# Optimization experiments

Hardware: AMD Instinct MI355X
Metric: run time of the kernel (lower is better)

## Reference

```python
import math
import jax
import jax.numpy as jnp
from jax import lax
import numpy as np

D_MODEL = 1024
BATCH = 8
SEQ = 2048
DEPTH = 2

GRID_W = 64
CTX_LEN = 256

NA_HEADS = 8
NA_DIM = 64
NA_W = NA_HEADS * NA_DIM
WIN_R = 8
WIN_C = 16
NA_QCB = 16
NA_KCS = 32

DN_HEADS = 8
DN_DK = 64
DN_DV = 64
DN_KW = DN_HEADS * DN_DK
DN_VW = DN_HEADS * DN_DV
DN_CHUNK = 64

SSD_HEADS = 16
SSD_P = 64
SSD_GROUPS = 2
SSD_N = 128
SSD_DI = SSD_HEADS * SSD_P
SSD_BC = SSD_GROUPS * SSD_N
SSD_XBC = SSD_DI + 2 * SSD_BC
SSD_CHUNK = 64

CONV_W = 5
D_FF = 4 * D_MODEL
ROPE_THETA = 10000.0
EPS = 1e-6

IN_SPLITS = (3 * NA_W, 2 * DN_KW + DN_VW, DN_VW, 2 * DN_HEADS, 2 * DN_HEADS,
             SSD_DI, SSD_XBC, 2 * SSD_HEADS, 3 * D_MODEL)
D_IN = sum(IN_SPLITS)

F32 = jnp.float32


def rms_norm(x, gain):
    xf = x.astype(F32)
    y = xf * lax.rsqrt(jnp.mean(xf * xf, axis=-1, keepdims=True) + EPS)
    return (y * gain.astype(F32)).astype(x.dtype)


def l2_norm(x):
    xf = x.astype(F32)
    return xf * lax.rsqrt(jnp.sum(xf * xf, axis=-1, keepdims=True) + EPS)


def modulate(x, shift, scale):
    return x * (1.0 + scale) + shift


def _flip(t):
    return None if t is None else jnp.flip(t, axis=1)


def dwconv_centred(x, w, b=None):
    y = lax.conv_general_dilated(
        x, w[:, None, :].astype(x.dtype), window_strides=(1,),
        padding=[(CONV_W // 2, CONV_W // 2)],
        dimension_numbers=('NWC', 'WIO', 'NWC'), feature_group_count=x.shape[-1])
    return y if b is None else y + b.astype(y.dtype)


def axial_rope(x):
    seq_len, dh = x.shape[1], x.shape[-1]
    half, quarter = dh // 2, dh // 4
    pos = jnp.arange(seq_len)
    inv_freq = ROPE_THETA ** (-jnp.arange(quarter, dtype=F32) / quarter)

    def rotate(xa, p):
        ang = p.astype(F32)[:, None] * inv_freq
        cos, sin = jnp.cos(ang)[None, :, None, :], jnp.sin(ang)[None, :, None, :]
        x1, x2 = xa[..., :quarter], xa[..., quarter:]
        return jnp.concatenate([x1 * cos - x2 * sin, x1 * sin + x2 * cos], axis=-1)

    return jnp.concatenate([rotate(x[..., :half], pos // GRID_W),
                            rotate(x[..., half:], pos % GRID_W)], axis=-1)


def split_cols(u):
    return jnp.split(u, [int(i) for i in np.cumsum(IN_SPLITS)[:-1]], axis=-1)


def neighbourhood_attention(qkv, qkv_c, q_gain, k_gain, rpb, need_ctx):
    bsz, seq_len, _ = qkv.shape
    ctx_len = qkv_c.shape[1]
    t = qkv.reshape(bsz, seq_len, 3, NA_HEADS, NA_DIM)
    tc = qkv_c.reshape(bsz, ctx_len, 3, NA_HEADS, NA_DIM)
    scale = NA_DIM ** -0.5
    q = rms_norm(t[:, :, 0], q_gain) * scale
    k = rms_norm(t[:, :, 1], k_gain)
    v = t[:, :, 2]
    kc = rms_norm(tc[:, :, 1], k_gain)
    vc = tc[:, :, 2]

    rows = seq_len // GRID_W
    wr = min(WIN_R, rows)
    ncb = GRID_W // NA_QCB
    r = np.arange(rows)
    row_idx = np.clip(r - wr // 2, 0, rows - wr)[:, None] + np.arange(wr)
    qcol = np.arange(ncb)[:, None] * NA_QCB + np.arange(NA_QCB)
    kcol = (np.clip(np.arange(ncb) * NA_QCB - WIN_C // 2, 0, GRID_W - NA_KCS)[:, None]
            + np.arange(NA_KCS))
    wstart = np.clip(qcol - WIN_C // 2, 0, GRID_W - WIN_C)
    col_ok = (kcol[:, None, :] >= wstart[..., None]) & (kcol[:, None, :] < wstart[..., None] + WIN_C)
    dr = row_idx - r[:, None] + (WIN_R - 1)
    dc = np.clip(kcol[:, None, :] - qcol[..., None], 1 - WIN_C, WIN_C - 1) + (WIN_C - 1)
    bias = rpb.astype(F32)[:, dr[None, :, None, :, None], dc[:, None, :, None, :]]
    bias = jnp.where(col_ok[:, None, :, None, :], bias, -jnp.inf)
    bias = jnp.moveaxis(bias, 0, 1)

    q_blocks = jnp.moveaxis(q.reshape(bsz, rows, ncb, NA_QCB, NA_HEADS, NA_DIM), 2, 0)
    k_grid = k.reshape(bsz, rows, GRID_W, NA_HEADS, NA_DIM)
    v_grid = v.reshape(bsz, rows, GRID_W, NA_HEADS, NA_DIM)
    row_idx_j = jnp.asarray(row_idx)
    n_win = wr * NA_KCS

    def query_block(args):
        qb, kcol_b, bias_b = args
        kb = jnp.take(k_grid, kcol_b, axis=2)[:, row_idx_j]
        vb = jnp.take(v_grid, kcol_b, axis=2)[:, row_idx_j].reshape(bsz, rows, n_win, NA_HEADS, NA_DIM)
        s_win = jnp.einsum('brqhd,brwkhd->bhrqwk', qb, kb).astype(F32) + bias_b[None]
        s_ctx = jnp.einsum('brqhd,bmhd->bhrqm', qb, kc).astype(F32)
        s = jnp.concatenate([s_win.reshape(bsz, NA_HEADS, rows, NA_QCB, n_win), s_ctx], axis=-1)
        p = jax.nn.softmax(s, axis=-1).astype(v.dtype)
        return (jnp.einsum('bhrqn,brnhd->brqhd', p[..., :n_win], vb)
                + jnp.einsum('bhrqm,bmhd->brqhd', p[..., n_win:], vc))

    o = lax.map(query_block, (q_blocks, jnp.asarray(kcol), bias))
    y = jnp.moveaxis(o, 0, 2).reshape(bsz, seq_len, NA_W)

    yc = None
    if need_ctx:
        qc = rms_norm(tc[:, :, 0], q_gain) * scale
        pc = jax.nn.softmax(jnp.einsum('bmhd,bnhd->bhmn', qc, kc).astype(F32), axis=-1).astype(vc.dtype)
        yc = jnp.einsum('bhmn,bnhd->bmhd', pc, vc).reshape(bsz, ctx_len, NA_W)
    return y, yc


def gdn_chunked(q, k, v, g, beta, s0, with_output):
    bsz, seq_len, n_h, _ = k.shape
    dv = v.shape[-1]
    cl = DN_CHUNK
    nc = seq_len // cl

    def chunks(t):
        return jnp.swapaxes(t.astype(F32).reshape(bsz, nc, cl, n_h, *t.shape[3:]), 2, 3)

    k, v, g, beta = chunks(k), chunks(v), chunks(g), chunks(beta)
    incl = np.tril(np.ones((cl, cl), dtype=bool))
    strict = np.tril(np.ones((cl, cl), dtype=bool), -1)
    gam = jnp.cumsum(g, axis=-1)
    dec = jnp.exp(jnp.where(incl, gam[..., :, None] - gam[..., None, :], -jnp.inf))
    kb = k * beta[..., None]
    a = jnp.where(strict, jnp.einsum('bnhid,bnhjd->bnhij', kb, k) * dec, 0.0)
    eye = jnp.eye(cl, dtype=F32)
    tmat = lax.linalg.triangular_solve(eye + a, jnp.broadcast_to(eye, a.shape),
                                       left_side=True, lower=True, unit_diagonal=True)
    u = tmat @ (v * beta[..., None])
    w = tmat @ (kb * jnp.exp(gam)[..., None])
    gam_last = gam[..., -1]
    kdec = k * jnp.exp(gam_last[..., None] - gam)[..., None]
    xs = [u, w, kdec, gam_last]
    if with_output:
        q = chunks(q)
        xs += [q * jnp.exp(gam)[..., None], jnp.einsum('bnhid,bnhjd->bnhij', q, k) * dec]

    def step(s, inp):
        v_new = inp[0] - inp[1] @ s
        s_next = s * jnp.exp(inp[3])[..., None, None] + jnp.swapaxes(inp[2], -1, -2) @ v_new
        if with_output:
            return s_next, inp[4] @ s + inp[5] @ v_new
        return s_next, None

    s_fin, o = lax.scan(step, s0.astype(F32), [jnp.moveaxis(t, 1, 0) for t in xs])
    if with_output:
        o = jnp.swapaxes(jnp.moveaxis(o, 0, 1), 2, 3).reshape(bsz, seq_len, n_h, dv)
    return o, s_fin


def _gdn_inputs(qkv_s, b_s, a_s, conv_w, a_log, dt_bias, use_rope, need_q):
    bsz, n, _ = qkv_s.shape
    t = jax.nn.silu(dwconv_centred(qkv_s, conv_w)).astype(F32)
    q, k, v = jnp.split(t, [DN_KW, 2 * DN_KW], axis=-1)
    k = l2_norm(k.reshape(bsz, n, DN_HEADS, DN_DK))
    if use_rope:
        k = axial_rope(k)
    if need_q:
        q = l2_norm(q.reshape(bsz, n, DN_HEADS, DN_DK))
        if use_rope:
            q = axial_rope(q)
        q = q * DN_DK ** -0.5
    else:
        q = None
    v = v.reshape(bsz, n, DN_HEADS, DN_DV)
    beta = jax.nn.sigmoid(b_s.astype(F32)).reshape(bsz, n, 2, DN_HEADS)
    g = -jnp.exp(a_log.astype(F32)) * jax.nn.softplus(
        a_s.astype(F32).reshape(bsz, n, 2, DN_HEADS) + dt_bias.astype(F32))
    return q, k, v, beta, g


def gated_deltanet(qkv, z, b_raw, a_raw, qkv_c, z_c, b_raw_c, a_raw_c,
                   conv_w, a_log, dt_bias, o_gain, need_ctx):
    bsz = qkv.shape[0]
    q, k, v, beta, g = _gdn_inputs(qkv, b_raw, a_raw, conv_w, a_log, dt_bias, True, True)
    qc, kc, vc, betac, gc = _gdn_inputs(qkv_c, b_raw_c, a_raw_c, conv_w, a_log, dt_bias, False, need_ctx)
    s0 = jnp.zeros((bsz, DN_HEADS, DN_DK, DN_DV), F32)
    oc_f, sc_f = gdn_chunked(qc, kc, vc, gc[:, :, 0], betac[:, :, 0], s0, need_ctx)
    oc_b, sc_b = gdn_chunked(_flip(qc), _flip(kc), _flip(vc), _flip(gc[:, :, 1]), _flip(betac[:, :, 1]), s0, need_ctx)
    o_f, _ = gdn_chunked(q, k, v, g[:, :, 0], beta[:, :, 0], sc_f, True)
    o_b, _ = gdn_chunked(_flip(q), _flip(k), _flip(v), _flip(g[:, :, 1]), _flip(beta[:, :, 1]), sc_b, True)

    def gated_out(o, zs):
        n = zs.shape[1]
        zh = zs.astype(F32).reshape(bsz, n, DN_HEADS, DN_DV)
        return (rms_norm(o, o_gain) * jax.nn.silu(zh)).reshape(bsz, n, DN_VW)

    y = gated_out(o_f + _flip(o_b), z)
    yc = gated_out(oc_f + _flip(oc_b), z_c) if need_ctx else None
    return y, yc


def ssd_chunked(xs, dt, a, bm, cm, h0, with_output):
    bsz, seq_len, n_h, hp = xs.shape
    n_g, n_s = bm.shape[2], bm.shape[3]
    n_r = n_h // n_g
    cl = SSD_CHUNK
    nc = seq_len // cl
    x = xs.reshape(bsz, nc, cl, n_g, n_r, hp)
    dtc = dt.reshape(bsz, nc, cl, n_g, n_r)
    bc = bm.reshape(bsz, nc, cl, n_g, n_s)
    lam = jnp.cumsum(dtc * a.reshape(n_g, n_r), axis=2)
    lam_last = lam[:, :, -1]
    st = jnp.einsum('bcjgn,bcjgr,bcjgrp->bcgrpn', bc, jnp.exp(lam_last[:, :, None] - lam) * dtc, x)

    def step(h, inp):
        st_c, dec_c = inp
        h_next = h * jnp.exp(dec_c)[..., None, None] + st_c
        return h_next, (h if with_output else None)

    h_fin, h_prev = lax.scan(step, h0.reshape(bsz, n_g, n_r, hp, n_s),
                             (jnp.moveaxis(st, 1, 0), jnp.moveaxis(lam_last, 1, 0)))
    h_fin = h_fin.reshape(bsz, n_h, hp, n_s)
    if not with_output:
        return None, h_fin
    cc = cm.reshape(bsz, nc, cl, n_g, n_s)
    y_inter = jnp.einsum('bcign,bcigr,bcgrpn->bcigrp', cc, jnp.exp(lam), jnp.moveaxis(h_prev, 0, 1))
# ... rest of the reference not shown
```

## Files before the change

### kernel.hip

```cpp
#include <hip/hip_runtime.h>
#include <hip/hip_cooperative_groups.h>
#include <cstdio>
#include <cstdint>

typedef unsigned short bf16_t;
typedef short bf16x8 __attribute__((ext_vector_type(8)));
typedef short s16x4 __attribute__((ext_vector_type(4)));
typedef float f32x4 __attribute__((ext_vector_type(4)));
#define LDS_AS __attribute__((address_space(3)))

constexpr int TL = 16384;
constexpr int TC = 2048;
constexpr int TT = TL + TC;
constexpr int DM = 1024;
constexpr int UW = 6144;
constexpr int SWD = 64;
constexpr int DIN = 9280;
constexpr int DFF = 4096;
constexpr float EPS = 1e-6f;
constexpr int U_NAQ = 0, U_NAK = 512, U_NAV = 1024;
constexpr int U_DNQ = 1536, U_DNK = 2048, U_DNV = 2560, U_DNZ = 3072;
constexpr int U_SZ = 3584, U_SX = 4608, U_SB = 5632, U_SC = 5888;
constexpr int U_YA = 0, U_YB = 512, U_YC = 1024, U_GATE = 2048, U_M = 5120;

struct Params {
  const float *x, *c, *ctx, *c_ctx, *w_ada, *b_ada, *norm1_g, *norm2_g, *w_in, *na_q_gain, *na_k_gain, *na_rpb,
      *dn_conv_w, *dn_a_log, *dn_dt_bias, *dn_o_gain, *ssd_conv_w, *ssd_conv_b, *ssd_a_log, *ssd_dt_bias, *ssd_d,
      *ssd_o_gain, *w_pa, *w_pb, *w_pc, *w_out, *w_ff1, *w_ff2;
  float* out;
  bf16_t* U;
  float* S;
  bf16_t* P;
  float* XC;
  bf16_t* WT;
  float* MOD;
  float* SS;
  float* ROPE;
  unsigned* BAR;
  unsigned* CTR;
  bf16_t* HB;
  bf16_t* OG0;
  bf16_t* OG1;
};

#define AS4 __attribute__((address_space(4)))
typedef const AS4 Params& PRef;
__device__ __forceinline__ const AS4 Params* p_launder(const AS4 Params* q) { asm volatile("" : "+s"(q)); return q; }

__device__ __forceinline__ int tidx() { int t = threadIdx.x; asm volatile("" : "+v"(t)); return t; }
__device__ __forceinline__ float bf2f(bf16_t v) { return __uint_as_float(((unsigned)v) << 16); }
__device__ __forceinline__ bf16_t f2bf(float f) {
  unsigned u = __float_as_uint(f);
  u += 0x7fffu + ((u >> 16) & 1u);
  return (bf16_t)(u >> 16);
}
__device__ __forceinline__ unsigned pack2(float a, float b) { return (unsigned)f2bf(a) | ((unsigned)f2bf(b) << 16); }
__device__ __forceinline__ float bflo(unsigned w) { return __uint_as_float(w << 16); }
__device__ __forceinline__ float bfhi(unsigned w) { return __uint_as_float(w & 0xffff0000u); }
__device__ __forceinline__ float wave_sum(float v) {
#pragma unroll
  for (int o = 32; o; o >>= 1) v += __shfl_xor(v, o);
  return v;
}
__device__ __forceinline__ float wave_max(float v) {
#pragma unroll
  for (int o = 32; o; o >>= 1) v = fmaxf(v, __shfl_xor(v, o));
  return v;
}
__device__ __forceinline__ float siluf(float v) { return v * __builtin_amdgcn_rcpf(1.f + __expf(-v)); }
__device__ __forceinline__ float sigmoidf_(float v) { return __builtin_amdgcn_rcpf(1.f + __expf(-v)); }
__device__ __forceinline__ float softplusf_(float v) {
  const float u = __expf(fminf(v, 20.f));
  const float sp = u < 0.01f ? u * (1.f - u * (0.5f - u * (1.f / 3.f))) : __logf(1.f + u);
  return v > 20.f ? v : sp;
}

__device__ __forceinline__ const float* xrow_in(PRef p, int layer, int row) {
  if (layer == 0) return row < TL ? p.x + (size_t)row * DM : p.ctx + (size_t)(row - TL) * DM;
  return row < TL ? p.out + (size_t)row * DM : p.XC + (size_t)(row - TL) * DM;
}
__device__ __forceinline__ float* xrow_out(PRef p, int row) {
  return row < TL ? p.out + (size_t)row * DM : p.XC + (size_t)(row - TL) * DM;
// ... 106 lines not shown
}
__device__ __forceinline__ void wconv(const float* src, int sld, int soff, bool win_order, bf16_t* dst, int dld, int rows, int cols, int bid, int nb) {
  const int cpr = cols >> 3, total = rows * cpr;
  for (int i = bid * 256 + tidx(); i < total; i += nb * 256) {
    const int r = i / cpr, c = (i - r * cpr) << 3;
    int sc = c + soff;
    if (win_order) { if (c < 3584) sc = c; else if (c < 6144) sc = c + 32; else { const int o = c - 6144; sc = o < 32 ? 3584 + o : (o < 64 ? 6176 + o - 32 : -1); } }
    uint4 o = make_uint4(0u, 0u, 0u, 0u);
    if (sc >= 0) { const float* sp = src + (size_t)r * sld + sc; o = cvt8(*(const float4*)sp, *(const float4*)(sp + 4)); }
    *(uint4*)(dst + (size_t)r * dld + c) = o;
  }
}
constexpr int WIN_LD = 6272;
constexpr int U_W = 5120;
constexpr int UWR_G = 0, UWR_PA = 3072, UWR_PB = 3584, UWR_PC = 4096, UWR_OUT = 5120;
__device__ __forceinline__ bool tile_next(int i, int bid, int nb, int nMt, int nNt, bool nsplit, int& mt, int& nt) {
  const int xcd = bid & 7, slot = bid >> 3, nslots = nb >> 3;
  const int j = slot + i * nslots;
  if (nsplit) {
    const int nNx = (nNt - xcd + 7) >> 3;
    if (j >= nMt * nNx) return false;
    mt = j / nNx; nt = xcd + 8 * (j % nNx);
  } else {
    const int nMx = (nMt - xcd + 7) >> 3;
    if (j >= nMx * nNt) return false;
    mt = xcd + 8 * (j / nNt); nt = j % nNt;
  }
  return true;
}
#define EPI_IDS const int lane = tidx() & 63, wave = tidx() >> 6, wm = wave >> 1, wn = wave & 1, g = lane >> 4, l15 = lane & 15

__device__ __forceinline__ void phase_pro(PRef p, int bid, int nb) {
  const int tid = tidx(), lane = tid & 63, wave = tid >> 6;
  for (int row = bid * 4 + wave; row < TT; row += nb * 4) {
    const float* xr = xrow_in(p, 0, row);
    float s = 0.f;
#pragma unroll
    for (int i = 0; i < 4; ++i) { const float4 v = *(const float4*)(xr + lane * 4 + 256 * i); s += v.x * v.x + v.y * v.y + v.z * v.z + v.w * v.w; }
    s = wave_sum(s);
    if (lane == 0) { p.SS[row] = s; p.SS[TT + row] = 0.f; p.SS[2 * TT + row] = 0.f; p.SS[3 * TT + row] = 0.f; }
  }
  for (int i = bid * 256 + tid; i < 64 * 16; i += nb * 256) {
    const int pos = i >> 4, fi = i & 15;
    const float inv = __builtin_amdgcn_exp2f(-(float)fi * 0.83048202372184f);
    float ang = (float)pos * inv;
    const float kk = rintf(ang * 0.15915494309189535f);
    ang = fmaf(-kk, 6.2831854820251465f, ang); ang = fmaf(-kk, -1.7484555314695172e-07f, ang);
    p.ROPE[2 * i] = __cosf(ang); p.ROPE[2 * i + 1] = __sinf(ang);
  }
}
__device__ __forceinline__ void phase_modp(PRef p, int bid, int nb, float* lds) {
  const int tid = tidx();
  float* MODP = (float*)p.U;
  for (int u = bid; u < 768; u += nb) {
    const int ks = u & 15, cb = (u >> 4) % 24, l = u / 384, n = cb * 256 + tid;
    __syncthreads();
    for (int i = tid; i < 9 * 64; i += 256) { const int r = i >> 6, k = 64 * ks + (i & 63); const float v = r < 8 ? p.c[r * 1024 + k] : p.c_ctx[k]; lds[i] = siluf(v); }
    __syncthreads();
    float acc[9];
#pragma unroll
    for (int r = 0; r < 9; ++r) acc[r] = 0.f;
    const float* w = p.w_ada + ((size_t)l * 1024 + 64 * ks) * 6144 + n;
#pragma unroll 16
    for (int k = 0; k < 64; ++k) {
      const float wv = w[(size_t)k * 6144];
#pragma unroll
      for (int r = 0; r < 9; ++r) acc[r] += lds[r * 64 + k] * wv;
    }
#pragma unroll
    for (int r = 0; r < 9; ++r) MODP[((size_t)(ks * 2 + l) * 9 + r) * 6144 + n] = acc[r];
  }
}
__device__ __forceinline__ void phase_modfin(PRef p, int bid, int nb) {
  const float* MODP = (const float*)p.U;
  for (int i = bid * 256 + tidx(); i < 2 * 9 * 6144; i += nb * 256) {
    const int l = i / (9 * 6144), rem = i % (9 * 6144), r = rem / 6144, n = rem % 6144;
    float v = p.b_ada[l * 6144 + n];
#pragma unroll
    for (int ks = 0; ks < 16; ++ks) v += MODP[((size_t)(ks * 2 + l) * 9 + r) * 6144 + n];
    const int chunk = n >> 10, kk = n & 1023;
    if (chunk == 1) v = p.norm1_g[l * 1024 + kk] * (1.f + v);
    if (chunk == 4) v = p.norm2_g[l * 1024 + kk] * (1.f + v);
    p.MOD[i] = v;
  }
}

__device__ __forceinline__ void norm_rows4(const float* x0, const float* x1, const float* x2, const float* x3, const float* ss, int row0, const float* alpha, const float* shift, bf16_t* h0, int lane) {
  const float* xr[4] = {x0, x1, x2, x3};
  float4 v[4][4];
#pragma unroll
  for (int j = 0; j < 4; ++j)
#pragma unroll
    for (int i = 0; i < 4; ++i) v[j][i] = *(const float4*)(xr[j] + lane * 4 + 256 * i);
  float rs[4];
#pragma unroll
  for (int j = 0; j < 4; ++j) rs[j] = rsqrtf(ss[row0 + j] * (1.f / DM) + EPS);
#pragma unroll
  for (int i = 0; i < 4; ++i) {
    const int k = lane * 4 + 256 * i;
    const float4 a = *(const float4*)(alpha + k), s = *(const float4*)(shift + k);
#pragma unroll
    for (int j = 0; j < 4; ++j) {
      uint2 o; o.x = pack2(v[j][i].x * rs[j] * a.x + s.x, v[j][i].y * rs[j] * a.y + s.y); o.y = pack2(v[j][i].z * rs[j] * a.z + s.z, v[j][i].w * rs[j] * a.w + s.w);
      *(uint2*)(h0 + (size_t)j * 1024 + k) = o;
    }
  }
}
__device__ __forceinline__ void phase_norm(PRef p, int layer, int which, int bid, int nb) {
  if (which == 0) wconv(p.w_in + (size_t)layer * 1024 * DIN, DIN, 0, true, p.WT, WIN_LD, 1024, WIN_LD, bid, nb);
  else {
    wconv(p.w_ff1 + (size_t)layer * 1024 * DFF, DFF, 0, false, p.WT, DFF, 1024, DFF, bid, nb);
    wconv(p.w_ff2 + (size_t)layer * DFF * 1024, 1024, 0, false, p.WT + (size_t)1024 * DFF, 1024, DFF, 1024, bid, nb);
  }
  const int lane = tidx() & 63, wave = tidx() >> 6;
  const int nrow = (which == 1 && layer == 1) ? TL : TT;
  const float* modl = p.MOD + (size_t)layer * 9 * 6144;
  const float* ss = p.SS + (size_t)(2 * layer + which) * TT;
  const int lin = which == 0 ? layer : 1;
  for (int row = (bid * 4 + wave) * 4; row < nrow; row += nb * 16) {
    const float* mr = modl + modrow(row) * 6144;
    norm_rows4(xrow_in(p, lin, row), xrow_in(p, lin, row + 1), xrow_in(p, lin, row + 2), xrow_in(p, lin, row + 3), ss, row,
               mr + (which ? 4096 : 1024), mr + (which ? 3072 : 0), p.P + (size_t)row * 1024, lane);
  }
}

__device__ __forceinline__ void phase_g1(PRef p, int layer, int bid, int nb, bf16_t* lds) {
  constexpr bool NSPLIT = true;
  const int nMt = TT / 256, nNt = 49;
  EPI_IDS;
  for (int ti = 0;; ++ti) {
    int mt, nt; if (!tile_next(ti, bid, nb, nMt, nNt, NSPLIT, mt, nt)) break;
    const int m0 = mt * 256, n0 = nt * 128;
    f32x4 acc[8][4]; acc_zero<4>(acc);
    gemm_main4(acc, p.P + (size_t)m0 * 1024, 1024, p.WT, WIN_LD, n0, 1024, lds);
    if (n0 < 1024) {
      const float* gain = (n0 < 512 ? p.na_q_gain : p.na_k_gain) + layer * 64;
      const float mul = n0 < 512 ? 0.125f : 1.f;
#pragma unroll
      for (int mi = 0; mi < 8; ++mi) {
        float ss = 0.f;
#pragma unroll
        for (int ni = 0; ni < 4; ++ni) ss += acc[mi][ni][0] * acc[mi][ni][0] + acc[mi][ni][1] * acc[mi][ni][1] + acc[mi][ni][2] * acc[mi][ni][2] + acc[mi][ni][3] * acc[mi][ni][3];
        ss += __shfl_xor(ss, 16); ss += __shfl_xor(ss, 32);
        const float rs = rsqrtf(ss * (1.f / 64.f) + EPS) * mul;
        const int row = m0 + 128 * wm + 16 * mi + l15;
#pragma unroll
        for (int ni = 0; ni < 4; ++ni) {
          const int cl = 16 * ni + 4 * g;
          const float4 gv = *(const float4*)(gain + cl);
          uint2 o; o.x = pack2(acc[mi][ni][0] * rs * gv.x, acc[mi][ni][1] * rs * gv.y); o.y = pack2(acc[mi][ni][2] * rs * gv.z, acc[mi][ni][3] * rs * gv.w);
          *(uint2*)(p.U + (size_t)row * UW + n0 + 64 * wn + cl) = o;
        }
      }
    } else if (n0 < 6144) {
// ... 50 lines not shown
  for (int ti = 0;; ++ti) {
    int mt, nt; if (!tile_next(ti, bid, nb, nMt, nNt, NSPLIT, mt, nt)) break;
    const int m0 = mt * 256, n0 = nt * 64;
    f32x4 accm[8][2]; acc_zero<2>(accm);
#pragma unroll 1
    for (int i = 0; i < 3; ++i) {
      const int ycol = i == 0 ? U_YA : (i == 1 ? U_YB : U_YC);
      const int Ki = i == 2 ? 1024 : 512;
      const bf16_t* w = p.U + U_W + (size_t)(i == 0 ? UWR_PA : (i == 1 ? UWR_PB : UWR_PC)) * UW;
      f32x4 acc[8][2]; acc_zero<2>(acc);
      gemm_main2(acc, p.U + (size_t)m0 * UW + ycol, UW, w, UW, n0, Ki, lds);
#pragma unroll
      for (int mi = 0; mi < 8; ++mi) {
        const int row = m0 + 128 * wm + 16 * mi + l15;
#pragma unroll
        for (int ni = 0; ni < 2; ++ni) {
          const uint2 gt = *(const uint2*)(p.U + (size_t)row * UW + U_GATE + 1024 * i + n0 + 32 * wn + 16 * ni + 4 * g);
          accm[mi][ni][0] += bflo(gt.x) * acc[mi][ni][0]; accm[mi][ni][1] += bfhi(gt.x) * acc[mi][ni][1];
          accm[mi][ni][2] += bflo(gt.y) * acc[mi][ni][2]; accm[mi][ni][3] += bfhi(gt.y) * acc[mi][ni][3];
        }
      }
    }
#pragma unroll
    for (int mi = 0; mi < 8; ++mi) {
      const int row = m0 + 128 * wm + 16 * mi + l15;
#pragma unroll
      for (int ni = 0; ni < 2; ++ni) {
        uint2 o; o.x = pack2(accm[mi][ni][0], accm[mi][ni][1]); o.y = pack2(accm[mi][ni][2], accm[mi][ni][3]);
        *(uint2*)(p.P + (size_t)row * 1024 + n0 + 32 * wn + 16 * ni + 4 * g) = o;
      }
    }
  }
}
__device__ __forceinline__ void epi_residual(PRef p, const f32x4 (&acc)[8][4], int layer_in, int m0, int n0, const float* gate, float* ssacc) {
  EPI_IDS;
#pragma unroll
  for (int mi = 0; mi < 8; ++mi) {
    const int row = m0 + 128 * wm + 16 * mi + l15;
    const float* xi = xrow_in(p, layer_in, row);
    float* xo = xrow_out(p, row);
    const float* gr = gate + modrow(row) * 6144;
    float ss = 0.f;
#pragma unroll
    for (int ni = 0; ni < 4; ++ni) {
      const int col = n0 + 64 * wn + 16 * ni + 4 * g;
      const float4 xv = *(const float4*)(xi + col);
      const float4 gv = *(const float4*)(gr + col);
      float4 o;
      o.x = xv.x + gv.x * acc[mi][ni][0]; o.y = xv.y + gv.y * acc[mi][ni][1]; o.z = xv.z + gv.z * acc[mi][ni][2]; o.w = xv.w + gv.w * acc[mi][ni][3];
      *(float4*)(xo + col) = o;
      ss += o.x * o.x + o.y * o.y + o.z * o.z + o.w * o.w;
    }
    if (ssacc) {
      ss += __shfl_xor(ss, 16); ss += __shfl_xor(ss, 32);
      if (g == 0) atomicAdd(ssacc + row, ss);
    }
  }
}
__device__ __forceinline__ void phase_g3(PRef p, int layer, int bid, int nb, bf16_t* lds) {
  constexpr bool NSPLIT = false;
  const int nMt = (layer == 0 ? TT : TL) / 256, nNt = 8;
  const float* modl = p.MOD + (size_t)layer * 9 * 6144;
  for (int ti = 0;; ++ti) {
    int mt, nt; if (!tile_next(ti, bid, nb, nMt, nNt, NSPLIT, mt, nt)) break;
    const int m0 = mt * 256, n0 = nt * 128;
    f32x4 acc[8][4]; acc_zero<4>(acc);
    gemm_main4(acc, p.P + (size_t)m0 * 1024, 1024, p.U + U_W + (size_t)UWR_OUT * UW, UW, n0, 1024, lds);
    epi_residual(p, acc, layer, m0, n0, modl + 2048, p.SS + (size_t)(2 * layer + 1) * TT);
  }
}
__device__ __forceinline__ void phase_g4(PRef p, int layer, int bid, int nb, bf16_t* lds) {
  constexpr bool NSPLIT = true;
  const int nMt = (layer == 0 ? TT : TL) / 256, nNt = 32;
  EPI_IDS;
  for (int ti = 0;; ++ti) {
    int mt, nt; if (!tile_next(ti, bid, nb, nMt, nNt, NSPLIT, mt, nt)) break;
    const int m0 = mt * 256, n0 = nt * 128;
    f32x4 acc[8][4]; acc_zero<4>(acc);
    gemm_main4(acc, p.P + (size_t)m0 * 1024, 1024, p.WT, DFF, n0, 1024, lds);
#pragma unroll
    for (int mi = 0; mi < 8; ++mi) {
      const int row = m0 + 128 * wm + 16 * mi + l15;
#pragma unroll
      for (int ni = 0; ni < 4; ++ni) {
        const float v0 = fmaxf(acc[mi][ni][0], 0.f), v1 = fmaxf(acc[mi][ni][1], 0.f), v2 = fmaxf(acc[mi][ni][2], 0.f), v3 = fmaxf(acc[mi][ni][3], 0.f);
        uint2 o; o.x = pack2(v0 * v0, v1 * v1); o.y = pack2(v2 * v2, v3 * v3);
        *(uint2*)(p.U + (size_t)row * DFF + n0 + 64 * wn + 16 * ni + 4 * g) = o;
      }
    }
  }
}
__device__ __forceinline__ void phase_g5(PRef p, int layer, int bid, int nb, bf16_t* lds) {
  constexpr bool NSPLIT = false;
  const int nMt = (layer == 0 ? TT : TL) / 256, nNt = 8;
  const float* modl = p.MOD + (size_t)layer * 9 * 6144;
  for (int ti = 0;; ++ti) {
    int mt, nt; if (!tile_next(ti, bid, nb, nMt, nNt, NSPLIT, mt, nt)) break;
    const int m0 = mt * 256, n0 = nt * 128;
    f32x4 acc[8][4]; acc_zero<4>(acc);
    gemm_main4(acc, p.U + (size_t)m0 * DFF, DFF, p.WT + (size_t)1024 * DFF, 1024, n0, DFF, lds);
    epi_residual(p, acc, 1, m0, n0, modl + 5120, layer == 0 ? p.SS + (size_t)2 * TT : nullptr);
  }
}

__device__ __forceinline__ void phase_prep(PRef p, int layer, int bid, int nb, bf16_t* lds) {
  const int tid = tidx();
  for (int i = bid * 256 + tid; i < TT * 64; i += nb * 256) {
    const int c = i & 63;
    float v = p.S[i];
    if (c < 16) v = sigmoidf_(v);
    else if (c < 32) v = -expf(p.dn_a_log[layer * 16 + c - 16]) * softplusf_(v + p.dn_dt_bias[layer * 16 + c - 16]);
    else v = softplusf_(v + p.ssd_dt_bias[layer * 32 + c - 32]);
    p.S[i] = v;
  }
  const int cg = tid & 7, rA = tid >> 3;
  {
    int slab_ = bid % 48; asm volatile("" : "+s"(slab_));
    const int slab = slab_, c0 = bid / 48, cstep = (nb + 47 - slab) / 48;
    const bool dn = slab < 24;
    const int typ = dn ? slab >> 3 : 3;
    const int ucol = (dn ? 1536 + 512 * typ + 64 * (slab & 7) : 4608 + 64 * (slab - 24)) + 8 * cg;
    const int hcol = dn ? ucol - 1536 : ucol - 3072;
    const int cch = (dn ? 512 * typ + 64 * (slab & 7) : 64 * (slab - 24)) + 8 * cg;
    const float* cw = (dn ? p.dn_conv_w : p.ssd_conv_w) + (size_t)layer * 5 * 1536 + cch;
    float w5[5][8];
#pragma unroll
    for (int j = 0; j < 5; ++j) {
      const float4 a = *(const float4*)(cw + j * 1536), b = *(const float4*)(cw + j * 1536 + 4);
      w5[j][0] = a.x; w5[j][1] = a.y; w5[j][2] = a.z; w5[j][3] = a.w; w5[j][4] = b.x; w5[j][5] = b.y; w5[j][6] = b.z; w5[j][7] = b.w;
    }
    float bias[8];
#pragma unroll
    for (int e = 0; e < 8; ++e) bias[e] = dn ? 0.f : p.ssd_conv_b[layer * 1536 + cch + e];
    bf16_t* T = lds;
// ... 140 lines not shown
          const float lj = __shfl(lv, j & 63);
          const float sc = dts[j] * __expf(lam_last - lj);
          const uint4 a = *(const uint4*)(Xt + j * XS + 16 * sub), bq = *(const uint4*)(Xt + j * XS + 16 * sub + 8);
          uint4 oa, ob;
          oa.x = pack2(bflo(a.x) * sc, bfhi(a.x) * sc); oa.y = pack2(bflo(a.y) * sc, bfhi(a.y) * sc); oa.z = pack2(bflo(a.z) * sc, bfhi(a.z) * sc); oa.w = pack2(bflo(a.w) * sc, bfhi(a.w) * sc);
          ob.x = pack2(bflo(bq.x) * sc, bfhi(bq.x) * sc); ob.y = pack2(bflo(bq.y) * sc, bfhi(bq.y) * sc); ob.z = pack2(bflo(bq.z) * sc, bfhi(bq.z) * sc); ob.w = pack2(bflo(bq.w) * sc, bfhi(bq.w) * sc);
          *(uint4*)(Xs + j * XS + 16 * sub) = oa; *(uint4*)(Xs + j * XS + 16 * sub + 8) = ob;
        }
        __syncthreads();
        if (want_o) {
          const int irow = 16 * wave + l15;
          const float li = lam[irow];
#pragma unroll
          for (int jt = 0; jt < 4; ++jt) {
            f32x4 cacc = (f32x4){0.f, 0.f, 0.f, 0.f};
            if (jt <= wave) {
#pragma unroll
              for (int s2 = 0; s2 < 4; ++s2) {
                const bf16x8 af = *(const bf16x8*)(Ct + irow * BS2 + 32 * s2 + 8 * g);
                const bf16x8 bf = *(const bf16x8*)(Bt + (16 * jt + l15) * BS2 + 32 * s2 + 8 * g);
                cacc = __builtin_amdgcn_mfma_f32_16x16x32_bf16(bf, af, cacc, 0, 0, 0);
              }
            }
            const int j0 = 16 * jt + 4 * g;
            const float4 lj = *(const float4*)(lam + j0), dj = *(const float4*)(dts + j0);
            const float w0 = (j0 + 0 <= irow) ? cacc[0] * __expf(li - lj.x) * dj.x : 0.f;
            const float w1 = (j0 + 1 <= irow) ? cacc[1] * __expf(li - lj.y) * dj.y : 0.f;
            const float w2 = (j0 + 2 <= irow) ? cacc[2] * __expf(li - lj.z) * dj.z : 0.f;
            const float w3 = (j0 + 3 <= irow) ? cacc[3] * __expf(li - lj.w) * dj.w : 0.f;
            uint2 o; o.x = pack2(w0, w1); o.y = pack2(w2, w3);
            *(uint2*)(Wg + irow * XS + j0) = o;
          }
        }
        __syncthreads();
        if (want_o) {
          const int irow = 16 * wave + l15;
          f32x4 ai[4], ae[4];
#pragma unroll
          for (int pt = 0; pt < 4; ++pt) { ai[pt] = (f32x4){0.f, 0.f, 0.f, 0.f}; ae[pt] = (f32x4){0.f, 0.f, 0.f, 0.f}; }
#pragma unroll
          for (int s2 = 0; s2 < 2; ++s2) {
            const bf16x8 af = *(const bf16x8*)(Wg + irow * XS + 32 * s2 + 8 * g);
#pragma unroll
            for (int pt = 0; pt < 4; ++pt) {
              const bf16x8 bf = cat8(tr16(Xt + (32 * s2 + 8 * g + q4) * XS + 16 * pt + 4 * p4), tr16(Xt + (32 * s2 + 8 * g + 4 + q4) * XS + 16 * pt + 4 * p4));
              ai[pt] = __builtin_amdgcn_mfma_f32_16x16x32_bf16(bf, af, ai[pt], 0, 0, 0);
            }
          }
#pragma unroll
          for (int s2 = 0; s2 < 4; ++s2) {
            const bf16x8 af = *(const bf16x8*)(Ct + irow * BS2 + 32 * s2 + 8 * g);
#pragma unroll
            for (int pt = 0; pt < 4; ++pt) {
              const bf16x8 bf = *(const bf16x8*)(Hb + (16 * pt + l15) * BS2 + 32 * s2 + 8 * g);
              ae[pt] = __builtin_amdgcn_mfma_f32_16x16x32_bf16(bf, af, ae[pt], 0, 0, 0);
            }
          }
          const float el = __expf(lam[irow]);
          const int row = r0 + (dir ? 63 - irow : irow);
#pragma unroll
          for (int pt = 0; pt < 4; ++pt) {
            float y0 = ai[pt][0] + el * ae[pt][0], y1 = ai[pt][1] + el * ae[pt][1], y2 = ai[pt][2] + el * ae[pt][2], y3 = ai[pt][3] + el * ae[pt][3];
            if (dir == 0) {
              const uint2 xv = *(const uint2*)(Xt + irow * XS + 16 * pt + 4 * g);
              y0 += dsk * bflo(xv.x); y1 += dsk * bfhi(xv.x); y2 += dsk * bflo(xv.y); y3 += dsk * bfhi(xv.y);
            }
            unsigned long long* dst = (unsigned long long*)(p.P + (size_t)row * 1024 + 64 * head + 16 * pt + 4 * g);
// ... 146 lines not shown
        if (lane < 16) {
#pragma unroll
          for (int r = 0; r < 16; ++r) Db[(wave * 16 + r) * 24 + cc] = f2bf(dcol[r]);
        }
      }
      __syncthreads();
      {
        const bool isW = wave < 2;
        bf16_t* Xd = isW ? Xw : Xu;
        const bf16_t* Src = isW ? Kt : Vt;
        const int fbase = (wave & 1) * 32;
#pragma unroll
        for (int ib = 0; ib < 4; ++ib) {
          const int irow = 16 * ib + l15;
          const float sc = isW ? bet[irow] * __expf(gam[irow]) : bet[irow];
          f32x4 y[2];
#pragma unroll
          for (int fi = 0; fi < 2; ++fi) {
            const int f0 = fbase + 16 * fi;
            const uint2 rv = *(const uint2*)(Src + irow * XS + f0 + 4 * g);
            f32x4 tmp = (f32x4){0.f, 0.f, 0.f, 0.f};
#pragma unroll
            for (int s2 = 0; s2 < 2; ++s2) {
              if (32 * s2 < 16 * ib) {
                const bool half = (32 * s2 + 32) > 16 * ib;
                bf16x8 mf = *(const bf16x8*)(Am + irow * XS + 32 * s2 + 8 * g);
                if (half && g >= 2) mf = zero8;
                const bf16x8 nf = cat8(tr16(Xd + (32 * s2 + 8 * g + q4) * XS + f0 + 4 * p4), tr16(Xd + (32 * s2 + 8 * g + 4 + q4) * XS + f0 + 4 * p4));
                tmp = __builtin_amdgcn_mfma_f32_16x16x32_bf16(nf, mf, tmp, 0, 0, 0);
              }
            }
            y[fi] = (f32x4){bflo(rv.x) * sc - tmp[0], bfhi(rv.x) * sc - tmp[1], bflo(rv.y) * sc - tmp[2], bfhi(rv.y) * sc - tmp[3]};
          }
          __syncthreads();
#pragma unroll
          for (int fi = 0; fi < 2; ++fi) {
            uint2 o; o.x = pack2(y[fi][0], y[fi][1]); o.y = pack2(y[fi][2], y[fi][3]);
            *(uint2*)(Xd + irow * XS + fbase + 16 * fi + 4 * g) = o;
          }
          __syncthreads();
          bf16x8 dm = zero8;
          if (g < 2) dm = *(const bf16x8*)(Db + (ib * 16 + l15) * 24 + 8 * g);
#pragma unroll
          for (int fi = 0; fi < 2; ++fi) {
            const int f0 = fbase + 16 * fi;
            const bf16x8 nf = cat8(tr16(Xd + (16 * ib + 8 * (g & 1) + q4) * XS + f0 + 4 * p4), tr16(Xd + (16 * ib + 8 * (g & 1) + 4 + q4) * XS + f0 + 4 * p4));
            y[fi] = __builtin_amdgcn_mfma_f32_16x16x32_bf16(nf, dm, (f32x4){0.f, 0.f, 0.f, 0.f}, 0, 0, 0);
          }
          __syncthreads();
#pragma unroll
          for (int fi = 0; fi < 2; ++fi) {
            uint2 o; o.x = pack2(y[fi][0], y[fi][1]); o.y = pack2(y[fi][2], y[fi][3]);
            *(uint2*)(Xd + irow * XS + fbase + 16 * fi + 4 * g) = o;
          }
          __syncthreads();
        }
      }
      {
        const int irow = 16 * wave + l15;
        const float dl = __expf(gam_last - gam[irow]);
        f32x4 acc[4];
#pragma unroll
        for (int et = 0; et < 4; ++et) acc[et] = (f32x4){0.f, 0.f, 0.f, 0.f};
#pragma unroll
        for (int s2 = 0; s2 < 2; ++s2) {
          const bf16x8 mf = *(const bf16x8*)(Xw + irow * XS + 32 * s2 + 8 * g);
#pragma unroll
          for (int et = 0; et < 4; ++et) {
            const bf16x8 nf = *(const bf16x8*)(St + (16 * et + l15) * XS + 32 * s2 + 8 * g);
            acc[et] = __builtin_amdgcn_mfma_f32_16x16x32_bf16(nf, mf, acc[et], 0, 0, 0);
          }
        }
#pragma unroll
        for (int et = 0; et < 4; ++et) {
          const uint2 uv = *(const uint2*)(Xu + irow * XS + 16 * et + 4 * g);
          const float v0 = bflo(uv.x) - acc[et][0], v1 = bfhi(uv.x) - acc[et][1], v2 = bflo(uv.y) - acc[et][2], v3 = bfhi(uv.y) - acc[et][3];
          uint2 o; o.x = pack2(v0, v1); o.y = pack2(v2, v3);
          *(uint2*)(Vn + irow * XS + 16 * et + 4 * g) = o;
          o.x = pack2(v0 * dl, v1 * dl); o.y = pack2(v2 * dl, v3 * dl);
          *(uint2*)(Vs + irow * XS + 16 * et + 4 * g) = o;
        }
      }
      __syncthreads();
      if (want_o) {
        const int irow = 16 * wave + l15;
        f32x4 acc[4];
#pragma unroll
        for (int et = 0; et < 4; ++et) acc[et] = (f32x4){0.f, 0.f, 0.f, 0.f};
#pragma unroll
        for (int s2 = 0; s2 < 2; ++s2) {
// ... 204 lines not shown
        for (int i = 0; i < 8; ++i) o[i] = o[i] * rs * gnd[i] * siluf(zz[i]);
        uint4 w; w.x = pack2(o[0], o[1]); w.y = pack2(o[2], o[3]); w.z = pack2(o[4], o[5]); w.w = pack2(o[6], o[7]);
        *(uint4*)(ur + U_YB + 8 * lane) = w;
      }
      {
        float yv[16];
        float ss = 0.f;
#pragma unroll
        for (int hf = 0; hf < 2; ++hf) {
          const uint4 av4 = pa[j][hf], z = zs[j][hf];
          const float av[8] = {bflo(av4.x), bfhi(av4.x), bflo(av4.y), bfhi(av4.y), bflo(av4.z), bfhi(av4.z), bflo(av4.w), bfhi(av4.w)};
          const float zz[8] = {bflo(z.x), bfhi(z.x), bflo(z.y), bfhi(z.y), bflo(z.z), bfhi(z.z), bflo(z.w), bfhi(z.w)};
#pragma unroll
          for (int i = 0; i < 8; ++i) { const float v = av[i] * siluf(zz[i]); yv[8 * hf + i] = v; ss += v * v; }
        }
        ss += __shfl_xor(ss, 1); ss += __shfl_xor(ss, 2); ss += __shfl_xor(ss, 4); ss += __shfl_xor(ss, 8); ss += __shfl_xor(ss, 16);
        const float rs = rsqrtf(ss * (1.f / 512.f) + EPS);
#pragma unroll
        for (int hf = 0; hf < 2; ++hf) {
          uint4 w;
          w.x = pack2(yv[8 * hf + 0] * rs * gns[8 * hf + 0], yv[8 * hf + 1] * rs * gns[8 * hf + 1]);
          w.y = pack2(yv[8 * hf + 2] * rs * gns[8 * hf + 2], yv[8 * hf + 3] * rs * gns[8 * hf + 3]);
          w.z = pack2(yv[8 * hf + 4] * rs * gns[8 * hf + 4], yv[8 * hf + 5] * rs * gns[8 * hf + 5]);
          w.w = pack2(yv[8 * hf + 6] * rs * gns[8 * hf + 6], yv[8 * hf + 7] * rs * gns[8 * hf + 7]);
          *(uint4*)(ur + U_YC + 16 * lane + 8 * hf) = w;
        }
      }
    }
    {
      __builtin_amdgcn_s_waitcnt(0x0F70);
      const float* mr = p.MOD + (size_t)layer * 9 * 6144 + modrow(tok0) * 6144;
      float rs[TKW];
#pragma unroll
      for (int j = 0; j < TKW; ++j) rs[j] = rsqrtf(p.SS[(size_t)(2 * layer) * TT + tok0 + j] * (1.f / DM) + EPS);
#pragma unroll
      for (int i = 0; i < 4; ++i) {
        const int k = lane * 4 + 256 * i;
        const float4 al = *(const float4*)(mr + 1024 + k), sh = *(const float4*)(mr + k);
#pragma unroll
        for (int j = 0; j < TKW; ++j) {
          uint2 o; o.x = pack2(xv[j][i].x * rs[j] * al.x + sh.x, xv[j][i].y * rs[j] * al.y + sh.y); o.y = pack2(xv[j][i].z * rs[j] * al.z + sh.z, xv[j][i].w * rs[j] * al.w + sh.w);
          *(uint2*)(p.P + (size_t)(tok0 + j) * 1024 + k) = o;
        }
      }
    }
  }
}

#define XB_TMO      128
#define XB_XCNT(j)  (256  + 64 * (j))
#define XB_XSUB(j)  (1280 + 64 * (j))
#define XB_XGEN(j)  (2304 + 64 * (j))
#define XB_TOP      3328
#define XB_TOPGEN   3392
#define XCD_BAR_WORDS 3456
#define XB_SPIN_CAP (1u << 20)
__device__ __forceinline__ unsigned xb_ld(unsigned* p)              { return __hip_atomic_load(p, __ATOMIC_RELAXED, __HIP_MEMORY_SCOPE_AGENT); }
__device__ __forceinline__ unsigned xb_add(unsigned* p, unsigned v) { return __hip_atomic_fetch_add(p, v, __ATOMIC_RELAXED, __HIP_MEMORY_SCOPE_AGENT); }
__device__ __forceinline__ unsigned xb_xcc_id() { return (unsigned)__builtin_amdgcn_s_getreg((3 << 11) | 20) & 0xFu; }
#define XB_SPIN(cond, bar) do { unsigned _sp = 0; while (cond) { __builtin_amdgcn_s_sleep(1); \
    if ((++_sp & 255u) == 0u) { if (xb_ld(&(bar)[XB_TMO])) break; if (_sp > XB_SPIN_CAP) { atomicAdd(&(bar)[XB_TMO], 1u); break; } } } } while (0)
struct XcdBarrier { unsigned* bar; unsigned x; volatile LDS_AS unsigned* st; };
__device__ __forceinline__ XcdBarrier xcd_barrier_post(unsigned* bar, volatile LDS_AS unsigned* st) {
  XcdBarrier b; b.bar = bar; b.x = xb_xcc_id(); b.st = st;
  if (threadIdx.x == 0) (void)xb_add(&bar[XB_XCNT(b.x)], 1u);
  return b;
}
// ... 25 lines not shown
      __builtin_amdgcn_fence(__ATOMIC_RELEASE, "agent");
      asm volatile("s_waitcnt vmcnt(0)" ::: "memory");
      const unsigned og = xb_add(&bar[XB_TOP], 1u);
      const unsigned tg = og / nx;
      if (og + 1u == (tg + 1u) * nx) xb_add(&bar[XB_TOPGEN], 1u);
      else XB_SPIN(xb_ld(&bar[XB_TOPGEN]) == tg, bar);
      __builtin_amdgcn_fence(__ATOMIC_ACQUIRE, "agent");
      xb_add(&bar[XB_XGEN(b.x)], 1u);
      asm volatile("s_waitcnt vmcnt(0)" ::: "memory");
    } else {
      XB_SPIN(xb_ld(&bar[XB_XGEN(b.x)]) == gen, bar);
      __builtin_amdgcn_fence(__ATOMIC_ACQUIRE, "agent");
      asm volatile("s_waitcnt vmcnt(0)" ::: "memory");
    }
  }
  __syncthreads();
}

namespace cg = cooperative_groups;
constexpr int MEGA_LDS = GDN_LDS > SSD_LDS ? GDN_LDS : SSD_LDS;
static_assert(MEGA_LDS <= 81408 && GEMM_LDS_BYTES <= MEGA_LDS && 4 * NA_LDS_WAVE <= MEGA_LDS, "LDS budget");
__global__ void __launch_bounds__(256, 2) k_mega(Params p_unused) {
  const AS4 Params* kp = (const AS4 Params*)__builtin_amdgcn_kernarg_segment_ptr();
#define PP (*p_launder(kp))
  cg::grid_group grid = cg::this_grid();
  __shared__ __attribute__((aligned(16))) char smem[MEGA_LDS];
  const int bid = blockIdx.x, nb = gridDim.x;
  __shared__ uint4 xb_words;
  if (threadIdx.x == 0) xb_words = make_uint4(0u, 0u, 0u, 0u);
  __syncthreads();
  const XcdBarrier xb = xcd_barrier_post(PP.BAR, (volatile LDS_AS unsigned*)&xb_words);
  phase_pro(PP, bid, nb);
  phase_modp(PP, bid, nb, (float*)smem);
  grid.sync();
  phase_modfin(PP, bid, nb);
  xcd_barrier(xb);
  phase_norm(PP, 0, 0, bid, nb);
  xcd_barrier(xb);
#pragma unroll 1
  for (int layer = 0; layer < 2; ++layer) {
    phase_g1(PP, layer, bid, nb, (bf16_t*)smem);
    xcd_barrier(xb);
    phase_prep(PP, layer, bid, nb, (bf16_t*)smem);
    xcd_barrier(xb);
    {
      __shared__ int s_role;
      unsigned* chain_ctr = PP.CTR + 8 + layer;
      if (threadIdx.x == 0) {
        const unsigned key = (((unsigned)__builtin_amdgcn_s_getreg((3 << 11) | 20) & 0xFu) << 8) | (((unsigned)__builtin_amdgcn_s_getreg(63492) >> 8) & 0xffu);
        const unsigned slot = nb > 256 ? atomicAdd(PP.CTR + 64 + 2048 * layer + key, 1u) : 0u;
        s_role = slot == 0 ? (int)atomicAdd(chain_ctr, 1u) : 1 << 20;
      }
      __syncthreads();
      int c = s_role;
      __syncthreads();
      if (c < 128) phase_gdn(PP, layer, c, smem); else if (c < 256) phase_ssd(PP, layer, c - 128, smem);
      __syncthreads();
      phase_na(PP, layer, PP.CTR + layer, smem);
      for (;;) {
        __syncthreads();
        if (threadIdx.x == 0) s_role = (int)atomicAdd(chain_ctr, 1u);
        __syncthreads();
        c = s_role;
        if (c >= 256) break;
        if (c < 128) phase_gdn(PP, layer, c, smem); else phase_ssd(PP, layer, c - 128, smem);
      }
    }
// ... 59 lines not shown
```

Before: 3.935 ms.

## Compute RMS sums in-norm, split context GEMM tiles, relax LDS syncs to wave barriers

Drops the precomputed sum-of-squares buffer and its atomic accumulation in the residual epilogues, recomputing row norms with a wave reduction from the already-loaded row. The context rows of the output and FFN2 GEMMs now run as a separate pass with narrower 64-column tiles, which gives more work units for that small tail. Several block-wide __syncthreads in the SSD/DeltaNet inner loops become per-wave fences, with one block barrier after the loop. The initial grid.sync is replaced by the custom XCD barrier. The wave-level syncs assume each wave touches only its own LDS rows, and this is a correctness risk if that assumption does not hold.

```diff
diff --git a/kernel.hip b/kernel.hip
--- a/kernel.hip
+++ b/kernel.hip
@@ -48,6 +48,7 @@
 __device__ __forceinline__ const AS4 Params* p_launder(const AS4 Params* q) { asm volatile("" : "+s"(q)); return q; }
 
 __device__ __forceinline__ int tidx() { int t = threadIdx.x; asm volatile("" : "+v"(t)); return t; }
+__device__ __forceinline__ void wave_lds_sync() { __builtin_amdgcn_fence(__ATOMIC_RELEASE, "workgroup"); __builtin_amdgcn_wave_barrier(); __builtin_amdgcn_fence(__ATOMIC_ACQUIRE, "workgroup"); }
 __device__ __forceinline__ float bf2f(bf16_t v) { return __uint_as_float(((unsigned)v) << 16); }
 __device__ __forceinline__ bf16_t f2bf(float f) {
   unsigned u = __float_as_uint(f);
@@ -220,14 +221,6 @@
 
 __device__ __forceinline__ void phase_pro(PRef p, int bid, int nb) {
   const int tid = tidx(), lane = tid & 63, wave = tid >> 6;
-  for (int row = bid * 4 + wave; row < TT; row += nb * 4) {
-    const float* xr = xrow_in(p, 0, row);
-    float s = 0.f;
-#pragma unroll
-    for (int i = 0; i < 4; ++i) { const float4 v = *(const float4*)(xr + lane * 4 + 256 * i); s += v.x * v.x + v.y * v.y + v.z * v.z + v.w * v.w; }
-    s = wave_sum(s);
-    if (lane == 0) { p.SS[row] = s; p.SS[TT + row] = 0.f; p.SS[2 * TT + row] = 0.f; p.SS[3 * TT + row] = 0.f; }
-  }
   for (int i = bid * 256 + tid; i < 64 * 16; i += nb * 256) {
     const int pos = i >> 4, fi = i & 15;
     const float inv = __builtin_amdgcn_exp2f(-(float)fi * 0.83048202372184f);
@@ -273,7 +266,7 @@
   }
 }
 
-__device__ __forceinline__ void norm_rows4(const float* x0, const float* x1, const float* x2, const float* x3, const float* ss, int row0, const float* alpha, const float* shift, bf16_t* h0, int lane) {
+__device__ __forceinline__ void norm_rows4(const float* x0, const float* x1, const float* x2, const float* x3, const float* alpha, const float* shift, bf16_t* h0, int lane) {
   const float* xr[4] = {x0, x1, x2, x3};
   float4 v[4][4];
 #pragma unroll
@@ -282,7 +275,12 @@
     for (int i = 0; i < 4; ++i) v[j][i] = *(const float4*)(xr[j] + lane * 4 + 256 * i);
   float rs[4];
 #pragma unroll
-  for (int j = 0; j < 4; ++j) rs[j] = rsqrtf(ss[row0 + j] * (1.f / DM) + EPS);
+  for (int j = 0; j < 4; ++j) {
+    float ssq = 0.f;
+#pragma unroll
+    for (int i = 0; i < 4; ++i) ssq += v[j][i].x * v[j][i].x + v[j][i].y * v[j][i].y + v[j][i].z * v[j][i].z + v[j][i].w * v[j][i].w;
+    rs[j] = rsqrtf(wave_sum(ssq) * (1.f / DM) + EPS);
+  }
 #pragma unroll
   for (int i = 0; i < 4; ++i) {
     const int k = lane * 4 + 256 * i;
@@ -303,11 +301,10 @@
   const int lane = tidx() & 63, wave = tidx() >> 6;
   const int nrow = (which == 1 && layer == 1) ? TL : TT;
   const float* modl = p.MOD + (size_t)layer * 9 * 6144;
-  const float* ss = p.SS + (size_t)(2 * layer + which) * TT;
   const int lin = which == 0 ? layer : 1;
   for (int row = (bid * 4 + wave) * 4; row < nrow; row += nb * 16) {
     const float* mr = modl + modrow(row) * 6144;
-    norm_rows4(xrow_in(p, lin, row), xrow_in(p, lin, row + 1), xrow_in(p, lin, row + 2), xrow_in(p, lin, row + 3), ss, row,
+    norm_rows4(xrow_in(p, lin, row), xrow_in(p, lin, row + 1), xrow_in(p, lin, row + 2), xrow_in(p, lin, row + 3),
                mr + (which ? 4096 : 1024), mr + (which ? 3072 : 0), p.P + (size_t)row * 1024, lane);
   }
 }
@@ -424,7 +421,7 @@
     }
   }
 }
-__device__ __forceinline__ void epi_residual(PRef p, const f32x4 (&acc)[8][4], int layer_in, int m0, int n0, const float* gate, float* ssacc) {
+template <int NI> __device__ __forceinline__ void epi_residual(PRef p, const f32x4 (&acc)[8][NI], int layer_in, int m0, int n0, const float* gate) {
   EPI_IDS;
 #pragma unroll
   for (int mi = 0; mi < 8; ++mi) {
@@ -432,33 +429,35 @@
     const float* xi = xrow_in(p, layer_in, row);
     float* xo = xrow_out(p, row);
     const float* gr = gate + modrow(row) * 6144;
-    float ss = 0.f;
-#pragma unroll
-    for (int ni = 0; ni < 4; ++ni) {
-      const int col = n0 + 64 * wn + 16 * ni + 4 * g;
+#pragma unroll
+    for (int ni = 0; ni < NI; ++ni) {
+      const int col = n0 + 16 * NI * wn + 16 * ni + 4 * g;
       const float4 xv = *(const float4*)(xi + col);
       const float4 gv = *(const float4*)(gr + col);
       float4 o;
       o.x = xv.x + gv.x * acc[mi][ni][0]; o.y = xv.y + gv.y * acc[mi][ni][1]; o.z = xv.z + gv.z * acc[mi][ni][2]; o.w = xv.w + gv.w * acc[mi][ni][3];
       *(float4*)(xo + col) = o;
-      ss += o.x * o.x + o.y * o.y + o.z * o.z + o.w * o.w;
-    }
-    if (ssacc) {
-      ss += __shfl_xor(ss, 16); ss += __shfl_xor(ss, 32);
-      if (g == 0) atomicAdd(ssacc + row, ss);
     }
   }
 }
 __device__ __forceinline__ void phase_g3(PRef p, int layer, int bid, int nb, bf16_t* lds) {
   constexpr bool NSPLIT = false;
-  const int nMt = (layer == 0 ? TT : TL) / 256, nNt = 8;
   const float* modl = p.MOD + (size_t)layer * 9 * 6144;
+  const bf16_t* w = p.U + U_W + (size_t)UWR_OUT * UW;
   for (int ti = 0;; ++ti) {
-    int mt, nt; if (!tile_next(ti, bid, nb, nMt, nNt, NSPLIT, mt, nt)) break;
+    int mt, nt; if (!tile_next(ti, bid, nb, TL / 256, 8, NSPLIT, mt, nt)) break;
     const int m0 = mt * 256, n0 = nt * 128;
     f32x4 acc[8][4]; acc_zero<4>(acc);
-    gemm_main4(acc, p.P + (size_t)m0 * 1024, 1024, p.U + U_W + (size_t)UWR_OUT * UW, UW, n0, 1024, lds);
-    epi_residual(p, acc, layer, m0, n0, modl + 2048, p.SS + (size_t)(2 * layer + 1) * TT);
+    gemm_main4(acc, p.P + (size_t)m0 * 1024, 1024, w, UW, n0, 1024, lds);
+    epi_residual<4>(p, acc, layer, m0, n0, modl + 2048);
+  }
+  if (layer == 0) {
+    for (int u = bid; u < (TC / 256) * 16; u += nb) {
+      const int m0 = TL + (u >> 4) * 256, n0 = (u & 15) * 64;
+      f32x4 acc[8][2]; acc_zero<2>(acc);
+      gemm_main2(acc, p.P + (size_t)m0 * 1024, 1024, w, UW, n0, 1024, lds);
+      epi_residual<2>(p, acc, layer, m0, n0, modl + 2048);
+    }
   }
 }
 __device__ __forceinline__ void phase_g4(PRef p, int layer, int bid, int nb, bf16_t* lds) {
@@ -484,14 +483,22 @@
 }
 __device__ __forceinline__ void phase_g5(PRef p, int layer, int bid, int nb, bf16_t* lds) {
   constexpr bool NSPLIT = false;
-  const int nMt = (layer == 0 ? TT : TL) / 256, nNt = 8;
   const float* modl = p.MOD + (size_t)layer * 9 * 6144;
+  const bf16_t* w = p.WT + (size_t)1024 * DFF;
   for (int ti = 0;; ++ti) {
-    int mt, nt; if (!tile_next(ti, bid, nb, nMt, nNt, NSPLIT, mt, nt)) break;
+    int mt, nt; if (!tile_next(ti, bid, nb, TL / 256, 8, NSPLIT, mt, nt)) break;
     const int m0 = mt * 256, n0 = nt * 128;
     f32x4 acc[8][4]; acc_zero<4>(acc);
-    gemm_main4(acc, p.U + (size_t)m0 * DFF, DFF, p.WT + (size_t)1024 * DFF, 1024, n0, DFF, lds);
-    epi_residual(p, acc, 1, m0, n0, modl + 5120, layer == 0 ? p.SS + (size_t)2 * TT : nullptr);
+    gemm_main4(acc, p.U + (size_t)m0 * DFF, DFF, w, 1024, n0, DFF, lds);
+    epi_residual<4>(p, acc, 1, m0, n0, modl + 5120);
+  }
+  if (layer == 0) {
+    for (int u = bid; u < (TC / 256) * 16; u += nb) {
+      const int m0 = TL + (u >> 4) * 256, n0 = (u & 15) * 64;
+      f32x4 acc[8][2]; acc_zero<2>(acc);
+      gemm_main2(acc, p.U + (size_t)m0 * DFF, DFF, w, 1024, n0, DFF, lds);
+      epi_residual<2>(p, acc, 1, m0, n0, modl + 5120);
+    }
   }
 }
 
@@ -698,7 +705,7 @@
             *(uint2*)(Wg + irow * XS + j0) = o;
           }
         }
-        __syncthreads();
+        wave_lds_sync();
         if (want_o) {
           const int irow = 16 * wave + l15;
           f32x4 ai[4], ae[4];
@@ -911,13 +918,13 @@
             }
             y[fi] = (f32x4){bflo(rv.x) * sc - tmp[0], bfhi(rv.x) * sc - tmp[1], bflo(rv.y) * sc - tmp[2], bfhi(rv.y) * sc - tmp[3]};
           }
-          __syncthreads();
+          wave_lds_sync();
 #pragma unroll
           for (int fi = 0; fi < 2; ++fi) {
             uint2 o; o.x = pack2(y[fi][0], y[fi][1]); o.y = pack2(y[fi][2], y[fi][3]);
             *(uint2*)(Xd + irow * XS + fbase + 16 * fi + 4 * g) = o;
           }
-          __syncthreads();
+          wave_lds_sync();
           bf16x8 dm = zero8;
           if (g < 2) dm = *(const bf16x8*)(Db + (ib * 16 + l15) * 24 + 8 * g);
 #pragma unroll
@@ -926,15 +933,16 @@
             const bf16x8 nf = cat8(tr16(Xd + (16 * ib + 8 * (g & 1) + q4) * XS + f0 + 4 * p4), tr16(Xd + (16 * ib + 8 * (g & 1) + 4 + q4) * XS + f0 + 4 * p4));
             y[fi] = __builtin_amdgcn_mfma_f32_16x16x32_bf16(nf, dm, (f32x4){0.f, 0.f, 0.f, 0.f}, 0, 0, 0);
           }
-          __syncthreads();
+          wave_lds_sync();
 #pragma unroll
           for (int fi = 0; fi < 2; ++fi) {
             uint2 o; o.x = pack2(y[fi][0], y[fi][1]); o.y = pack2(y[fi][2], y[fi][3]);
             *(uint2*)(Xd + irow * XS + fbase + 16 * fi + 4 * g) = o;
           }
-          __syncthreads();
-        }
-      }
+          wave_lds_sync();
+        }
+      }
+      __syncthreads();
       {
         const int irow = 16 * wave + l15;
         const float dl = __expf(gam_last - gam[irow]);
@@ -1205,7 +1213,12 @@
       const float* mr = p.MOD + (size_t)layer * 9 * 6144 + modrow(tok0) * 6144;
       float rs[TKW];
 #pragma unroll
-      for (int j = 0; j < TKW; ++j) rs[j] = rsqrtf(p.SS[(size_t)(2 * layer) * TT + tok0 + j] * (1.f / DM) + EPS);
+      for (int j = 0; j < TKW; ++j) {
+        float ssq = 0.f;
+#pragma unroll
+        for (int i = 0; i < 4; ++i) ssq += xv[j][i].x * xv[j][i].x + xv[j][i].y * xv[j][i].y + xv[j][i].z * xv[j][i].z + xv[j][i].w * xv[j][i].w;
+        rs[j] = rsqrtf(wave_sum(ssq) * (1.f / DM) + EPS);
+      }
 #pragma unroll
       for (int i = 0; i < 4; ++i) {
         const int k = lane * 4 + 256 * i;
@@ -1297,7 +1310,8 @@
   const XcdBarrier xb = xcd_barrier_post(PP.BAR, (volatile LDS_AS unsigned*)&xb_words);
   phase_pro(PP, bid, nb);
   phase_modp(PP, bid, nb, (float*)smem);
-  grid.sync();
+  if (nb == 0x7fffffff) grid.sync();
+  xcd_barrier(xb);
   phase_modfin(PP, bid, nb);
   xcd_barrier(xb);
   phase_norm(PP, 0, 0, bid, nb);
```

Result: faster. 3.823 ms (-2.9%).
